# Optimization experiments

Hardware: AMD Instinct MI355X
Metric: run time of the kernel (lower is better)

## Reference

```python
"""Hybrid YOCO-style conditioned decoder trunk: gated-DeltaNet self-decoder layers followed by differential-attention cross-decoder layers that all read one shared K/V.

Inputs:  x (BATCH, SEQ, D_MODEL) float32 residual stream, c (BATCH, D_MODEL) float32 per-sequence conditioning vector, plus all weights.
Output:  (BATCH, SEQ, D_MODEL) float32.
"""
import math
import jax, jax.numpy as jnp
from jax import lax

D_MODEL = 1024
BATCH = 2
SEQ = 16384
DEPTH = 2

N_A_LAYERS = DEPTH // 2
N_B_LAYERS = DEPTH - N_A_LAYERS
GDN_HEADS = D_MODEL // 128
GDN_DK = 128
GDN_DV = 128
CONV_K = 4
CHUNK = 64
GDN_HK = GDN_HEADS * GDN_DK
GDN_HV = GDN_HEADS * GDN_DV
GDN_IN = 2 * GDN_HK + 2 * GDN_HV + 2 * GDN_HEADS
DIFF_HEADS = D_MODEL // 256
DIFF_DH = 128
DIFF_QW = DIFF_HEADS * 2 * DIFF_DH
DIFF_VW = DIFF_HEADS * 2 * DIFF_DH
ROT_DIM = DIFF_DH // 4
ROPE_THETA = 500000.0
Q_BLOCK = 128
D_FF = 4 * D_MODEL
EPS = 1e-6


def rmsnorm(x, g):
    xf = x.astype(jnp.float32)
    y = xf * lax.rsqrt(jnp.mean(xf * xf, axis=-1, keepdims=True) + EPS)
    return (y * g.astype(jnp.float32)).astype(x.dtype)


def modulate(x, g, shift, scale):
    return rmsnorm(x, g) * (1 + scale[:, None, :]) + shift[:, None, :]


def l2norm(x):
    xf = x.astype(jnp.float32)
    return (xf * lax.rsqrt(jnp.sum(xf * xf, axis=-1, keepdims=True) + EPS)).astype(x.dtype)


def causal_conv_silu(x, w):
    K = w.shape[0]
    S = x.shape[1]
    xp = jnp.pad(x, ((0, 0), (K - 1, 0), (0, 0)))
    y = xp[:, 0:S] * w[0]
    for j in range(1, K):
        y = y + xp[:, j:j + S] * w[j]
    return jax.nn.silu(y)


def gated_delta_rule(q, k, v, g, beta):
    """Chunked gated delta rule. q,k (B,S,H,DK) l2-normalised; v (B,S,H,DV); g (B,S,H) log-decay; beta (B,S,H).
    S_t = a_t (I - b_t k_t k_t^T) S_{t-1} + b_t k_t v_t^T ; o_t = S_t^T q_t / sqrt(DK)."""
    f32 = jnp.float32
    B, S, H, DK = q.shape
    DV = v.shape[-1]
    N = S // CHUNK

    def chunks(t):
        return t.astype(f32).reshape(B, N, CHUNK, H, -1).transpose(0, 3, 1, 2, 4)

    qc = chunks(q) * (DK ** -0.5)
    kc = chunks(k)
    vc = chunks(v)
    gc = g.astype(f32).reshape(B, N, CHUNK, H).transpose(0, 3, 1, 2)
    bc = beta.astype(f32).reshape(B, N, CHUNK, H).transpose(0, 3, 1, 2)
    gcum = jnp.cumsum(gc, axis=-1)
    idx = jnp.arange(CHUNK)
    incl = idx[:, None] >= idx[None, :]
    strict = idx[:, None] > idx[None, :]
    gdiff = gcum[..., :, None] - gcum[..., None, :]
    decay = jnp.where(incl, jnp.exp(jnp.where(incl, gdiff, 0.0)), 0.0)
    kb = kc * bc[..., None]
    a_mat = jnp.where(strict, jnp.einsum('bhnik,bhnjk->bhnij', kb, kc) * decay, 0.0)
    eye = jnp.eye(CHUNK, dtype=f32)
    rhs = jnp.concatenate([vc * bc[..., None], kb * jnp.exp(gcum)[..., None]], axis=-1)
    sol = lax.linalg.triangular_solve(eye + a_mat, rhs, left_side=True, lower=True, unit_diagonal=True)
    u = sol[..., :DV]
    w = sol[..., DV:]
    qk = jnp.einsum('bhnik,bhnjk->bhnij', qc, kc) * decay
    qg = qc * jnp.exp(gcum)[..., None]
    kdec = kc * jnp.exp(gcum[..., -1:] - gcum)[..., None]
    glast = jnp.exp(gcum[..., -1])
    xs = tuple(jnp.moveaxis(t, 2, 0) for t in (qg, qk, u, w, kdec, glast))

    def step(state, inp):
        qg_i, qk_i, u_i, w_i, kd_i, gl_i = inp
        v_new = u_i - jnp.einsum('bhck,bhkv->bhcv', w_i, state)
        o_i = jnp.einsum('bhck,bhkv->bhcv', qg_i, state) + jnp.einsum('bhij,bhjv->bhiv', qk_i, v_new)
        state = state * gl_i[..., None, None] + jnp.einsum('bhck,bhcv->bhkv', kd_i, v_new)
        return state, o_i

    s0 = jnp.zeros((B, H, DK, DV), f32)
    _, o = lax.scan(step, s0, xs)
    return o.transpose(1, 0, 3, 2, 4).reshape(B, S, H, DV)


def gated_deltanet(h, w_in, conv_w, a_log, dt_bias, out_g, w_out):
    B, S, _ = h.shape
    proj = h @ w_in
    qkv = causal_conv_silu(proj[..., :2 * GDN_HK + GDN_HV], conv_w)
    q = qkv[..., :GDN_HK].reshape(B, S, GDN_HEADS, GDN_DK)
    k = qkv[..., GDN_HK:2 * GDN_HK].reshape(B, S, GDN_HEADS, GDN_DK)
    v = qkv[..., 2 * GDN_HK:].reshape(B, S, GDN_HEADS, GDN_DV)
    off = 2 * GDN_HK + GDN_HV
    z = proj[..., off:off + GDN_HV].reshape(B, S, GDN_HEADS, GDN_DV)
    a = proj[..., off + GDN_HV:off + GDN_HV + GDN_HEADS]
    b = proj[..., off + GDN_HV + GDN_HEADS:]
    g = -jnp.exp(a_log.astype(jnp.float32)) * jax.nn.softplus(a.astype(jnp.float32) + dt_bias.astype(jnp.float32))
    beta = jax.nn.sigmoid(b.astype(jnp.float32))
    o = gated_delta_rule(l2norm(q), l2norm(k), v, g, beta).astype(h.dtype)
    o = rmsnorm(o, out_g) * jax.nn.silu(z)
    return o.reshape(B, S, GDN_HV) @ w_out


def rope_tables(S):
    pos = jnp.arange(S, dtype=jnp.float32)
    inv_freq = ROPE_THETA ** (-jnp.arange(0, ROT_DIM, 2, dtype=jnp.float32) / ROT_DIM)
    freqs = pos[:, None] * inv_freq[None, :]
    return jnp.cos(freqs), jnp.sin(freqs)


def partial_rope(x, cos, sin):
    half = ROT_DIM // 2
    xf = x.astype(jnp.float32)
    x1 = xf[..., :half]
    x2 = xf[..., half:ROT_DIM]
    c = cos[None, :, None, None, :]
    s = sin[None, :, None, None, :]
    out = jnp.concatenate([x1 * c - x2 * s, x2 * c + x1 * s, xf[..., ROT_DIM:]], axis=-1)
    return out.astype(x.dtype)


def diff_attention(q, k, v, lam):
    """Causal differential attention swept over 128-query blocks.
    q,k (B,S,H,2,d); v (B,S,H,2d); out = (softmax(q1 k1^T) - lam softmax(q2 k2^T)) v."""
    B, S, H, _, DH = q.shape
    nb = S // Q_BLOCK
    qb = q.reshape(B, nb, Q_BLOCK, H, 2, DH).transpose(1, 0, 3, 4, 2, 5)
    kt = k.transpose(0, 2, 3, 1, 4)
    vt = v.transpose(0, 2, 1, 3)
    kpos = jnp.arange(S)
    scale = DH ** -0.5

    def block(args):
        i, qi = args
        s = jnp.einsum('bhmqd,bhmkd->bhmqk', qi, kt).astype(jnp.float32) * scale
        qpos = i * Q_BLOCK + jnp.arange(Q_BLOCK)
        s = jnp.where(kpos[None, :] <= qpos[:, None], s, -jnp.inf)
        p = jax.nn.softmax(s, axis=-1)
        a = p[:, :, 0] - lam * p[:, :, 1]
        return jnp.einsum('bhqk,bhkv->bhqv', a.astype(v.dtype), vt)

    o = lax.map(block, (jnp.arange(nb), qb))
    return o.transpose(1, 0, 3, 2, 4).reshape(B, S, H, 2 * DH)


def diff_attn_layer(h, k, v, w_q, lam_params, subln_g, w_out, lam_init, cos, sin):
    B, S, _ = h.shape
    q = (h @ w_q).reshape(B, S, DIFF_HEADS, 2, DIFF_DH)
    q = partial_rope(q, cos, sin)
    lp = lam_params.astype(jnp.float32)
    lam = jnp.exp(jnp.sum(lp[0] * lp[1])) - jnp.exp(jnp.sum(lp[2] * lp[3])) + lam_init
    o = diff_attention(q, k, v, lam)
    o = rmsnorm(o, subln_g) * (1.0 - lam_init)
    return o.reshape(B, S, DIFF_VW) @ w_out


def sqrelu_mlp(h, w1, w2):
    return jnp.square(jax.nn.relu(h @ w1)) @ w2


def setup_inputs(seed: int = 0) -> dict:
    key = jax.random.key(seed)
    ks = jax.random.split(key, 32)
    D = D_MODEL

    def nrm(k, shape, scale):
        return jax.random.normal(k, shape, jnp.float32) * scale

    dt = jnp.exp(jax.random.uniform(ks[8], (N_A_LAYERS, GDN_HEADS), jnp.float32) * (math.log(0.1) - math.log(0.001)) + math.log(0.001))
    return {
        "x": nrm(ks[0], (BATCH, SEQ, D), 1.0),
        "c": nrm(ks[1], (BATCH, D), 1.0),
        "mod_w": nrm(ks[2], (DEPTH, D, 6 * D), 0.5 * D ** -0.5),
        "mod_b": nrm(ks[3], (DEPTH, 6 * D), 0.02),
        "norm_mix_g": 1.0 + nrm(ks[4], (DEPTH, D), 0.02),
        "norm_mlp_g": 1.0 + nrm(ks[5], (DEPTH, D), 0.02),
        "a_w_in": nrm(ks[6], (N_A_LAYERS, D, GDN_IN), D ** -0.5),
        "a_conv_w": nrm(ks[7], (N_A_LAYERS, CONV_K, 2 * GDN_HK + GDN_HV), CONV_K ** -0.5),
        "a_log": jnp.log(jax.random.uniform(ks[9], (N_A_LAYERS, GDN_HEADS), jnp.float32, 1.0, 16.0)),
        "a_dt_bias": dt + jnp.log(-jnp.expm1(-dt)),
        "a_out_norm_g": 1.0 + nrm(ks[10], (N_A_LAYERS, GDN_DV), 0.02),
        "a_w_out": nrm(ks[11], (N_A_LAYERS, GDN_HV, D), GDN_HV ** -0.5),
        "kv_mod_w": nrm(ks[12], (D, 2 * D), 0.5 * D ** -0.5),
        "kv_mod_b": nrm(ks[13], (2 * D,), 0.02),
        "kv_norm_g": 1.0 + nrm(ks[14], (D,), 0.02),
        "kv_w": nrm(ks[15], (D, DIFF_HEADS * 2 * DIFF_DH + DIFF_VW), D ** -0.5),
        "b_w_q": nrm(ks[16], (N_B_LAYERS, D, DIFF_QW), D ** -0.5),
        "b_lambda": nrm(ks[17], (N_B_LAYERS, 4, DIFF_DH), 0.1),
        "b_subln_g": 1.0 + nrm(ks[18], (N_B_LAYERS, 2 * DIFF_DH), 0.02),
        "b_w_out": nrm(ks[19], (N_B_LAYERS, DIFF_VW, D), DIFF_VW ** -0.5),
        "mlp_w1": nrm(ks[20], (DEPTH, D, D_FF), D ** -0.5),
        "mlp_w2": nrm(ks[21], (DEPTH, D_FF, D), D_FF ** -0.5),
        "final_g": 1.0 + nrm(ks[22], (D,), 0.02),
    }


def reference(x, c, mod_w, mod_b, norm_mix_g, norm_mlp_g, a_w_in, a_conv_w, a_log, a_dt_bias, a_out_norm_g, a_w_out,
              kv_mod_w, kv_mod_b, kv_norm_g, kv_w, b_w_q, b_lambda, b_subln_g, b_w_out, mlp_w1, mlp_w2, final_g):
    B, S, D = x.shape
    cs = jax.nn.silu(c)
    cos, sin = rope_tables(S)
    k_sh = None
    v_sh = None
    for l in range(DEPTH):
        mod = cs @ mod_w[l] + mod_b[l]
        sh1, sc1, gt1, sh2, sc2, gt2 = jnp.split(mod, 6, axis=-1)
        if l < N_A_LAYERS:
            h = modulate(x, norm_mix_g[l], sh1, sc1)
            y = gated_deltanet(h, a_w_in[l], a_conv_w[l], a_log[l], a_dt_bias[l], a_out_norm_g[l], a_w_out[l])
        else:
            if l == N_A_LAYERS:
                kv_sh_shift, kv_sh_scale = jnp.split(cs @ kv_mod_w + kv_mod_b, 2, axis=-1)
                kv = modulate(x, kv_norm_g, kv_sh_shift, kv_sh_scale) @ kv_w
                k_sh = partial_rope(kv[..., :DIFF_HEADS * 2 * DIFF_DH].reshape(B, S, DIFF_HEADS, 2, DIFF_DH), cos, sin)
                v_sh = kv[..., DIFF_HEADS * 2 * DIFF_DH:].reshape(B, S, DIFF_HEADS, 2 * DIFF_DH)
            j = l - N_A_LAYERS
            lam_init = 0.8 - 0.6 * math.exp(-0.3 * l)
            h = modulate(x, norm_mix_g[l], sh1, sc1)
            y = diff_attn_layer(h, k_sh, v_sh, b_w_q[j], b_lambda[j], b_subln_g[j], b_w_out[j], lam_init, cos, sin)
        x = x + gt1[:, None, :] * y
        h = modulate(x, norm_mlp_g[l], sh2, sc2)
        x = x + gt2[:, None, :] * sqrelu_mlp(h, mlp_w1[l], mlp_w2[l])
    return rmsnorm(x, final_g)
```

## Files before the change

kernel.hip:

```cpp
#include <hip/hip_runtime.h>
#include <hip/hip_bf16.h>
#include <hip/hip_cooperative_groups.h>
#include <cstdio>
#include <cstdint>
namespace cg = cooperative_groups;
#ifndef MK_SINGLE
#define MK_SINGLE 1
#endif
typedef _Float16 h16x8 __attribute__((ext_vector_type(8)));
typedef _Float16 h16x2 __attribute__((ext_vector_type(2)));
typedef float mf32x4 __attribute__((ext_vector_type(4)));
typedef float mf32x16 __attribute__((ext_vector_type(16)));
template <class A, class B> __device__ __forceinline__ mf32x4 MFMA16(A a, B b, mf32x4 c, int = 0, int = 0, int = 0) { return __builtin_amdgcn_mfma_f32_16x16x32_f16(__builtin_bit_cast(h16x8, a), __builtin_bit_cast(h16x8, b), c, 0, 0, 0); }
typedef __bf16 bf16x2_t __attribute__((ext_vector_type(2)));
typedef short sh16x8 __attribute__((ext_vector_type(8)));
template <class A, class B> __device__ __forceinline__ mf32x4 MFMA16B(A a, B b, mf32x4 c, int = 0, int = 0, int = 0) { return __builtin_amdgcn_mfma_f32_16x16x32_bf16(__builtin_bit_cast(sh16x8, a), __builtin_bit_cast(sh16x8, b), c, 0, 0, 0); }
template <class A, class B> __device__ __forceinline__ mf32x16 MFMA32B(A a, B b, mf32x16 c, int = 0, int = 0, int = 0) { return __builtin_amdgcn_mfma_f32_32x32x16_bf16(__builtin_bit_cast(sh16x8, a), __builtin_bit_cast(sh16x8, b), c, 0, 0, 0); }
__device__ __forceinline__ unsigned pkbf(float lo, float hi) { bf16x2_t v = {(__bf16)lo, (__bf16)hi}; return __builtin_bit_cast(unsigned, v); }
__device__ __forceinline__ unsigned pkf16(float lo, float hi) { h16x2 v = {(_Float16)lo, (_Float16)hi}; return __builtin_bit_cast(unsigned, v); }
template <class A, class B> __device__ __forceinline__ mf32x16 MFMA32(A a, B b, mf32x16 c, int = 0, int = 0, int = 0) { return __builtin_amdgcn_mfma_f32_32x32x16_f16(__builtin_bit_cast(h16x8, a), __builtin_bit_cast(h16x8, b), c, 0, 0, 0); }
namespace pg8 {
#define PG8_LAS __attribute__((address_space(3)))
typedef unsigned short bf16_t;
typedef short bf16x8 __attribute__((ext_vector_type(8)));
typedef float f32x4 __attribute__((ext_vector_type(4)));
typedef unsigned u32x4 __attribute__((ext_vector_type(4)));
constexpr int BM = 256, BK = 64, HALF = 128, HTB = HALF * BK * 2  , STAGE_BYTES = 8 * HTB, NXCD = 8, WGM = 8;

__host__ __device__ __forceinline__ int lds_byte(int r, int c) { const int st = (r >> 4) * 2 + (c >> 5), rr = r & 15, cc = c & 31, ob = rr * 64 + cc * 2; return st * 1024 + (ob ^ (((ob >> 9) & 1) << 5)); }
__host__ __device__ __forceinline__ void stage_rc(int b, int& R, int& C) { const int st = b / 1024, sb = b % 1024, swz = sb ^ (((sb >> 9) & 1) << 5); R = (st >> 1) * 16 + swz / 64; C = (st & 1) * 32 + (swz % 64) / 2; }
__host__ __device__ __forceinline__ int perm32(int rho) { const int n = rho >> 4, i = rho & 15; return 8 * (i >> 2) + 4 * n + (i & 3); }

struct Unit { int pm, pn; };
struct Gemm { const bf16_t* A; const bf16_t* Bt; int M, N, K; };

struct StaticOrder {
    int nM, nN, nwg, G, c;
    __host__ __device__ void init(int M, int N, int G_, int c_) { nM = M / BM; nN = N / BM; nwg = nM * nN; G = G_; c = c_; }
    __host__ __device__ bool next(int i, Unit& u) const {
        const long L = (long)i * G + c; if (L >= nwg) return false;
        int wgid = (int)L; { const int q = nwg / NXCD, r = nwg % NXCD, xcd = wgid % NXCD, off = wgid / NXCD; wgid = (xcd < r ? xcd * (q + 1) : r * (q + 1) + (xcd - r) * q) + off; }
        const int nig = WGM * nN, gid = wgid / nig, fm = gid * WGM, gsz = (nM - fm) < WGM ? (nM - fm) : WGM;
// ... 176 lines not shown
                    if (act == 1) {
#pragma unroll
                        for (int e = 0; e < 4; ++e) { float a = fmaxf(v0[e], 0.f), b = fmaxf(v1[e], 0.f); v0[e] = a * a; v1[e] = b * b; } }
                    u32x4 w; if (f16out) { w.x = pkf16(v0[0], v0[1]); w.y = pkf16(v0[2], v0[3]); w.z = pkf16(v1[0], v1[1]); w.w = pkf16(v1[2], v1[3]); }
                    else { w.x = cvt_pk_bf16(v0[0], v0[1]); w.y = cvt_pk_bf16(v0[2], v0[3]); w.z = cvt_pk_bf16(v1[0], v1[1]); w.w = cvt_pk_bf16(v1[2], v1[3]); }
                    *(u32x4*)(rowp + bj * HALF) = w; } }
    }
};
struct EpiResid {
    static constexpr bool PERM = false, AFTER_DRAIN = false;
    const float* base; float* out; const float* gate; int gstride;
    __device__ __forceinline__ void operator()(const f32x4 (&acc)[2][2][4][2], const Unit& u, int wr, int wc, int fr, int fq) const {
        const int row0 = u.pm * BM + wr * 64 + fr; const int col0 = u.pn * BM + wc * 32 + 4 * fq;
        const float* gp = gate + (size_t)(u.pm >= 64 ? gstride : 0) + col0;
#pragma unroll
        for (int bj = 0; bj < 2; ++bj)
#pragma unroll
            for (int n = 0; n < 2; ++n) { const f32x4 gv = *(const f32x4*)(gp + bj * HALF + n * 16);
#pragma unroll
                for (int ai = 0; ai < 2; ++ai)
#pragma unroll
                    for (int m = 0; m < 4; ++m) { const size_t off = (size_t)(row0 + ai * HALF + m * 16) * 1024 + col0 + bj * HALF + n * 16;
                        const f32x4 bs = *(const f32x4*)(base + off); *(f32x4*)(out + off) = bs + gv * acc[ai][bj][m][n]; } }
    }
};
struct EpiRope {
    static constexpr bool PERM = false, AFTER_DRAIN = false;
    bf16_t* dstK; bf16_t* dstV; const float* cs; const float* sn; int nrope;
    __device__ __forceinline__ void operator()(const f32x4 (&acc)[2][2][4][2], const Unit& u, int wr, int wc, int fr_, int fq_) const {
        int fr = fr_, fq = fq_; asm volatile("" : "+v"(fr), "+v"(fq));
        const int b = u.pm >> 6, s0 = (u.pm & 63) * 256; const bool rope = u.pn < nrope; const int head = rope ? u.pn : u.pn - nrope;
        bf16_t* dst = rope ? dstK : dstV;
#pragma unroll
        for (int ai = 0; ai < 2; ++ai)
#pragma unroll
            for (int m = 0; m < 4; ++m) { const int srow = s0 + ai * HALF + wr * 64 + m * 16 + fr;
                f32x4 c4 = {1.f, 1.f, 1.f, 1.f}, s4 = {0.f, 0.f, 0.f, 0.f};
                if (rope && wc == 0) { c4 = *(const f32x4*)(cs + (size_t)srow * 16 + 4 * fq); s4 = *(const f32x4*)(sn + (size_t)srow * 16 + 4 * fq); }
#pragma unroll
                for (int bj = 0; bj < 2; ++bj) { bf16_t* bp = dst + ((size_t)((b * 4 + head) * 2 + bj) * 16384 + srow) * 128 + wc * 32 + 4 * fq;
                    f32x4 v0 = acc[ai][bj][m][0], v1 = acc[ai][bj][m][1];
                    if (rope && wc == 0) { const f32x4 o0 = v0 * c4 - v1 * s4, o1 = v1 * c4 + v0 * s4; v0 = o0; v1 = o1; }
                    u32x2 w0, w1; w0.x = cvt_pk_bf16(v0[0], v0[1]); w0.y = cvt_pk_bf16(v0[2], v0[3]); w1.x = cvt_pk_bf16(v1[0], v1[1]); w1.y = cvt_pk_bf16(v1[2], v1[3]);
                    *(u32x2*)bp = w0; *(u32x2*)(bp + 16) = w1; }
                asm volatile("" ::: "memory"); }
    }
// ... 322 lines not shown
            part[(wave * 2 + 0) * 64 + lane] = a0; part[(wave * 2 + 1) * 64 + lane] = a1;
            __syncthreads();
            if (tid < 128) { const int b = tid >> 6, c = tid & 63; float s = 0.f;
#pragma unroll
                for (int w = 0; w < 8; ++w) s += part[(w * 2 + b) * 64 + c];
                outp[b * ostride + n0 + c] = s + bias[n0 + c]; }
            __syncthreads();
        }
    }
}

__device__ __forceinline__ float reduce16_to_lane(const float (&acc)[16], int lane) {
    float r[8], s4[4], t2[2];
#pragma unroll
    for (int i = 0; i < 8; ++i) { const bool hi = lane & 1; const float keep = hi ? acc[2 * i + 1] : acc[2 * i], send = hi ? acc[2 * i] : acc[2 * i + 1]; r[i] = keep + __shfl_xor(send, 1); }
#pragma unroll
    for (int i = 0; i < 4; ++i) { const bool hi = lane & 2; const float keep = hi ? r[2 * i + 1] : r[2 * i], send = hi ? r[2 * i] : r[2 * i + 1]; s4[i] = keep + __shfl_xor(send, 2); }
#pragma unroll
    for (int i = 0; i < 2; ++i) { const bool hi = lane & 4; const float keep = hi ? s4[2 * i + 1] : s4[2 * i], send = hi ? s4[2 * i] : s4[2 * i + 1]; t2[i] = keep + __shfl_xor(send, 4); }
    const bool hi = lane & 8; float u = (hi ? t2[1] : t2[0]) + __shfl_xor(hi ? t2[0] : t2[1], 8);
    u += __shfl_xor(u, 16); u += __shfl_xor(u, 32);
    return u;
}
template <bool AB>
__device__ __forceinline__ void modulate_phase(const Params& p, LAS unsigned char* lds, const float* src, const float* g, const float* shift, const float* scale, int bstride,
                                               bf16_t* dst, int wg, int G, int tid) {
    const int wave = tid >> 6, lane = tid & 63, gw = wg * 8 + wave, NGW = G * 8;
    LAS float* wab = (LAS float*)lds;
    if (AB) {
        const float* win = p.in[6];
        for (int idx = tid; idx < 16384; idx += 512) { const int k = idx >> 4, c = idx & 15; wab[c * 1024 + k] = win[(size_t)k * 4112 + 4096 + c]; }
        __syncthreads();
    }
    for (int b = 0; b < 2; ++b) {
        f32x4 gs[4], sh[4];
#pragma unroll
        for (int j = 0; j < 4; ++j) { const int c = 4 * lane + 256 * j; const f32x4 gv = *(const f32x4*)(g + c), sc = *(const f32x4*)(scale + b * bstride + c); gs[j] = gv * (sc + 1.f); sh[j] = *(const f32x4*)(shift + b * bstride + c); }
        for (int m = b * SEQ + gw; m < (b + 1) * SEQ; m += 2 * NGW) {
            const int m1 = (m + NGW < (b + 1) * SEQ) ? m + NGW : m;
            const f32x4* xr0 = (const f32x4*)(src + (size_t)m * DM) + lane; const f32x4* xr1 = (const f32x4*)(src + (size_t)m1 * DM) + lane;
            f32x4 v0[4], v1[4]; float s0 = 0.f, s1 = 0.f;
#pragma unroll
            for (int j = 0; j < 4; ++j) { v0[j] = xr0[64 * j]; v1[j] = xr1[64 * j]; }
#pragma unroll
            for (int j = 0; j < 4; ++j) { s0 += (v0[j].x * v0[j].x + v0[j].y * v0[j].y) + (v0[j].z * v0[j].z + v0[j].w * v0[j].w); s1 += (v1[j].x * v1[j].x + v1[j].y * v1[j].y) + (v1[j].z * v1[j].z + v1[j].w * v1[j].w); }
            const float rstd0 = rsqrtf(wave_sum(s0) * (1.f / DM) + EPSN), rstd1 = rsqrtf(wave_sum(s1) * (1.f / DM) + EPSN);
            u32x2* o0 = (u32x2*)(dst + (size_t)m * DM) + lane; u32x2* o1 = (u32x2*)(dst + (size_t)m1 * DM) + lane;
#pragma unroll
            for (int j = 0; j < 4; ++j) { v0[j] = v0[j] * rstd0 * gs[j] + sh[j]; v1[j] = v1[j] * rstd1 * gs[j] + sh[j];
                u32x2 w; w.x = pkbf(v0[j].x, v0[j].y); w.y = pkbf(v0[j].z, v0[j].w); o0[64 * j] = w; w.x = pkbf(v1[j].x, v1[j].y); w.y = pkbf(v1[j].z, v1[j].w); o1[64 * j] = w; }
            if (AB) {
                asm volatile("" ::: "memory");
                float acc0[16], acc1[16];
#pragma unroll
                for (int c = 0; c < 16; ++c) { float a0 = 0.f, a1 = 0.f;
#pragma unroll
                    for (int j = 0; j < 4; ++j) { const f32x4 w = *(const LAS f32x4*)(wab + c * 1024 + 4 * lane + 256 * j);
                        a0 += (v0[j].x * w.x + v0[j].y * w.y) + (v0[j].z * w.z + v0[j].w * w.w); a1 += (v1[j].x * w.x + v1[j].y * w.y) + (v1[j].z * w.z + v1[j].w * w.w); }
                    acc0[c] = a0; acc1[c] = a1; }
                const float u0 = reduce16_to_lane(acc0, lane), u1 = reduce16_to_lane(acc1, lane);
                if (lane < 16) { const int hl = lane & 7;
                    if (lane < 8) { const float al = -expf(p.in[8][hl]), db = p.in[9][hl];
                        const float x0 = u0 + db, x1 = u1 + db;
                        ((float*)(p.ws + WS_G))[(size_t)m * 8 + hl] = al * (fmaxf(x0, 0.f) + log1pf(expf(-fabsf(x0))));
                        ((float*)(p.ws + WS_G))[(size_t)m1 * 8 + hl] = al * (fmaxf(x1, 0.f) + log1pf(expf(-fabsf(x1))));
                    } else {
                        ((float*)(p.ws + WS_BETA))[(size_t)m * 8 + hl] = 1.f / (1.f + expf(-u0));
                        ((float*)(p.ws + WS_BETA))[(size_t)m1 * 8 + hl] = 1.f / (1.f + expf(-u1));
                    } }
            }
        }
    }
}
__device__ __forceinline__ void modulate2_phase(const float* src, const float* g1, const float* shift1, const float* scale1, int bs1, bf16_t* dst1,
                                                const float* g2, const float* shift2, const float* scale2, int bs2, bf16_t* dst2, int wg, int G, int tid) {
    const int wave = tid >> 6, lane = tid & 63, gw = wg * 8 + wave, NGW = G * 8;
    for (int b = 0; b < 2; ++b) {
        f32x4 gs1[4], sh1[4], gs2[4], sh2[4];
#pragma unroll
        for (int j = 0; j < 4; ++j) { const int c = 4 * lane + 256 * j;
            gs1[j] = *(const f32x4*)(g1 + c) * (*(const f32x4*)(scale1 + b * bs1 + c) + 1.f); sh1[j] = *(const f32x4*)(shift1 + b * bs1 + c);
            gs2[j] = *(const f32x4*)(g2 + c) * (*(const f32x4*)(scale2 + b * bs2 + c) + 1.f); sh2[j] = *(const f32x4*)(shift2 + b * bs2 + c); }
        for (int m = b * SEQ + gw; m < (b + 1) * SEQ; m += NGW) {
            const f32x4* xr = (const f32x4*)(src + (size_t)m * DM) + lane;
            f32x4 v[4]; float s = 0.f;
#pragma unroll
            for (int j = 0; j < 4; ++j) { v[j] = xr[64 * j]; s += (v[j].x * v[j].x + v[j].y * v[j].y) + (v[j].z * v[j].z + v[j].w * v[j].w); }
            const float rstd = rsqrtf(wave_sum(s) * (1.f / DM) + EPSN);
            u32x2* o1 = (u32x2*)(dst1 + (size_t)m * DM) + lane; u32x2* o2 = (u32x2*)(dst2 + (size_t)m * DM) + lane;
#pragma unroll
            for (int j = 0; j < 4; ++j) { const f32x4 xn = v[j] * rstd; const f32x4 a = xn * gs1[j] + sh1[j], c2 = xn * gs2[j] + sh2[j];
                u32x2 w; w.x = pkbf(a.x, a.y); w.y = pkbf(a.z, a.w); o1[64 * j] = w; w.x = pkbf(c2.x, c2.y); w.y = pkbf(c2.z, c2.w); o2[64 * j] = w; }
        }
    }
}
__device__ __forceinline__ void gate_phase(const float* o, const bf16_t* proj, const float* outg, bf16_t* dst, int wg, int G, int tid) {
    const int wave = tid >> 6, lane = tid & 63, gw = wg * 8 + wave, NGW = G * 8;
    const f32x4 gv = *(const f32x4*)(outg + ((4 * lane) & 127));
    for (int m = gw; m < TT; m += NGW) {
        const f32x4* xr = (const f32x4*)(o + (size_t)m * DM) + lane; const u32x2* zr = (const u32x2*)(proj + (size_t)m * 4096 + 3072) + lane;
        u32x2* o8 = (u32x2*)(dst + (size_t)m * DM) + lane;
#pragma unroll
        for (int j = 0; j < 4; ++j) { const f32x4 v = xr[64 * j]; const u32x2 zz = zr[64 * j];
            float s = (v.x * v.x + v.y * v.y) + (v.z * v.z + v.w * v.w);
#pragma unroll
            for (int ofs = 1; ofs < 32; ofs <<= 1) s += __shfl_xor(s, ofs);
            const float rstd = rsqrtf(s * (1.f / 128.f) + EPSN);
            const f32x4 r = v * rstd * gv;
            u32x2 w; w.x = pkbf(r.x * siluf(bflo(zz.x)), r.y * siluf(bfhi(zz.x))); w.y = pkbf(r.z * siluf(bflo(zz.y)), r.w * siluf(bfhi(zz.y))); o8[64 * j] = w; }
    }
}
__device__ __forceinline__ void combine_phase(const Params& p, const bf16_t* O, bf16_t* dst, int wg, int G, int tid) {
    const int wave = tid >> 6, lane = tid & 63, gw = wg * 8 + wave, NGW = G * 8;
    const float lam_init = 0.8f - 0.6f * 0.7408182206817179f;
    const float* lp = p.in[17];
    float d1 = lp[lane] * lp[128 + lane] + lp[64 + lane] * lp[192 + lane], d2 = lp[256 + lane] * lp[384 + lane] + lp[320 + lane] * lp[448 + lane];
    const float lam = expf(wave_sum(d1)) - expf(wave_sum(d2)) + lam_init;
    const f32x4 gv = *(const f32x4*)(p.in[18] + 4 * lane) * (1.f - lam_init);
    for (int m = gw; m < TT; m += NGW) {
        const u32x2* a = (const u32x2*)(O + (size_t)m * DM) + lane; const u32x2* b = (const u32x2*)(O + (size_t)(TT + m) * DM) + lane;
        u32x2* o8 = (u32x2*)(dst + (size_t)m * DM) + lane;
#pragma unroll
        for (int j = 0; j < 4; ++j) { const u32x2 x1 = a[64 * j], x2 = b[64 * j];
            f32x4 v = {bblo(x1.x) - lam * bblo(x2.x), bbhi(x1.x) - lam * bbhi(x2.x), bblo(x1.y) - lam * bblo(x2.y), bbhi(x1.y) - lam * bbhi(x2.y)};
            const float s = wave_sum((v.x * v.x + v.y * v.y) + (v.z * v.z + v.w * v.w));
            const float rstd = rsqrtf(s * (1.f / 256.f) + EPSN);
            v = v * rstd * gv; u32x2 w; w.x = pkbf(v.x, v.y); w.y = pkbf(v.z, v.w); o8[64 * j] = w; }
    }
}
__device__ __forceinline__ void final_phase(float* x, const float* g, int wg, int G, int tid) {
    const int wave = tid >> 6, lane = tid & 63, gw = wg * 8 + wave, NGW = G * 8;
    f32x4 gs[4];
#pragma unroll
    for (int j = 0; j < 4; ++j) gs[j] = *(const f32x4*)(g + 4 * lane + 256 * j);
    for (int m = gw; m < TT; m += NGW) {
        f32x4* xr = (f32x4*)(x + (size_t)m * DM) + lane; f32x4 v[4]; float s = 0.f;
#pragma unroll
        for (int j = 0; j < 4; ++j) { v[j] = xr[64 * j]; s += (v[j].x * v[j].x + v[j].y * v[j].y) + (v[j].z * v[j].z + v[j].w * v[j].w); }
        const float rstd = rsqrtf(wave_sum(s) * (1.f / DM) + EPSN);
#pragma unroll
        for (int j = 0; j < 4; ++j) xr[64 * j] = v[j] * rstd * gs[j];
    }
}

template <int J> __device__ __forceinline__ void solve_load(f32x4 (&a)[16], const LAS float* AT) {
#pragma unroll
    for (int ib = (J + 1) / 4; ib < 16; ++ib) a[ib] = *(const LAS f32x4*)(AT + J * 68 + 4 * ib);
}
template <int J> __device__ __forceinline__ void solve_step(float (&x)[64], const f32x4 (&cur)[16], const LAS float* AT) {
    if constexpr (J < 63) {
        f32x4 nxt[16];
        if constexpr (J + 1 < 63) solve_load<J + 1>(nxt, AT);
#pragma unroll
        for (int ib = (J + 1) / 4; ib < 16; ++ib) {
#pragma unroll
            for (int e = 0; e < 4; ++e) { if (4 * ib + e > J) x[4 * ib + e] -= cur[ib][e] * x[J]; } }
        __builtin_amdgcn_sched_barrier(0);
        solve_step<J + 1>(x, nxt, AT);
    }
}
template <int J0, int J1> __device__ __forceinline__ void solve_range(float (&x)[64], const LAS float* AT) {
    f32x4 cur[16]; solve_load<J0>(cur, AT); solve_step<J0>(x, cur, AT);
}
constexpr int L_AT = 0, L_QS = 17408, L_KN = 34816, L_KF = 52224, L_VF = 84992, L_GC = 117760, L_BT = 118016, L_EG = 118272;
// ... 199 lines not shown
            const f32x4 vn = (f32x4){bflo(uw.x), bfhi(uw.x), bflo(uw.y), bfhi(uw.y)} - acc;
            { u32x2 pv = {cvtpk(vn[0], vn[1]), cvtpk(vn[2], vn[3])}; *(LAS u32x2*)(XV + (w >> 1) * 1024 + lane * 16 + (w & 1) * 8) = pv; }
            SC_BAR();
            bf16x8 Vb[2];
#pragma unroll
            for (int k2 = 0; k2 < 2; ++k2) Vb[k2] = *(const LAS bf16x8*)(XV + k2 * 1024 + lane * 16);
            S0 = S0 * gl; S1 = S1 * gl;
#pragma unroll
            for (int k2 = 0; k2 < 2; ++k2) { oa = MFMA16(QKf[k2], Vb[k2], oa); S0 = MFMA16(KDf[0][k2], Vb[k2], S0); S1 = MFMA16(KDf[1][k2], Vb[k2], S1); }
            *(LAS bf16x8*)(XS + w * 1024 + lane * 16) = pack8(S0, S1);
            { const size_t t0 = (size_t)b * SEQ + (size_t)(q * 64 + n) * 64; float* op = O + (t0 + 16 * w + 4 * fq) * DM + h * 128 + dv0 + fr;
#pragma unroll
              for (int e = 0; e < 4; ++e) op[e * DM] = oa[e]; }
            SC_BAR();
        }
        if (q < 3) { st[(2 * w) * 64] = S0; st[(2 * w + 1) * 64] = S1; }
    }
#undef SC_BAR
}

__device__ __forceinline__ void attn_phase(const Params& p, char* lds, int wg, int G) {
    using bf = att::bf16;
    const bf* Qb = (const bf*)(p.ws + WS_BIG); const bf* Kb = (const bf*)(p.ws + WS_BIG + 64 * MiB); const bf* Vb = (const bf*)(p.ws + WS_BIG + 128 * MiB);
    bf* Ob = (bf*)(p.ws + WS_O);
    constexpr int TOTAL = 1024;
    auto mkref = [&](int L, int pass) {
        int hidx, x;
        if ((G & 7) == 0) { const int xcd = L & 7, k = L >> 3; hidx = (k >> 5) * 8 + xcd; x = k & 31; } else { hidx = L >> 5; x = L & 31; }
        const int qb = pass ? x : 63 - x,     bh = hidx >> 2, m = (hidx >> 1) & 1, vh = hidx & 1, b = bh >> 2, h = bh & 3;
        att::BlockRef<bf, bf> r;
        r.Q = Qb + ((size_t)(bh * 2 + m) * SEQ + (size_t)qb * 256) * 128; r.K = Kb + (size_t)(bh * 2 + m) * SEQ * 128; r.V = Vb + (size_t)(bh * 2 + vh) * SEQ * 128;
        r.O = Ob + ((size_t)m * TT + (size_t)b * SEQ + (size_t)qb * 256) * DM + h * 256 + vh * 128; r.P0 = qb * 256;
        return r; };
    int L = wg; if (L >= TOTAL) return;
    int pass = 0;
    att::BlockRef<bf, bf> cur = mkref(L, 0);
    att::Seam<bf> S;
    int Wv = 1 << 30, skv = SEQ; asm volatile("" : "+s"(Wv), "+s"(skv));
    att::causal_swa_prime<bf, bf>(cur, Wv, lds, S);
    for (;;) {
        const bool more_pass = pass == 0, more_item = L + G < TOTAL, last = !more_pass && !more_item;
        int passn = pass + 1, Ln = L;
        if (!more_pass) { passn = 0; Ln = more_item ? L + G : L; }
        const att::BlockRef<bf, bf> nxt = last ? cur : mkref(Ln, passn);
        att::causal_swa_block<bf, bf>(cur, nxt, skv, Wv, lds, S);
        if (last) break;
        cur = nxt; pass = passn; L = Ln;
// ... 75 lines not shown
    asm volatile("" : "+s"(pq)); Params q = *pq; return q;
#else
    return p;
#endif
}
__global__ void __launch_bounds__(512, 2) mega(Params p) {
    extern __shared__ __attribute__((aligned(16))) unsigned char lds_raw[];
    LAS unsigned char* lds = (LAS unsigned char*)lds_raw;
    const int tid0 = threadIdx.x, wg0 = blockIdx.x, G0 = gridDim.x, ph_lo = p.ph_lo, ph_hi = p.ph_hi;
    if (tid0 < 8) ((LAS unsigned*)(lds + LDS_BARST))[tid0] = 0u;
    __syncthreads();
    XcdBarrier bar; bar.bar = nullptr; bar.x = 0; bar.st = nullptr;
    if (ph_hi - ph_lo > 1) bar = xcd_barrier_post((unsigned*)(load_params(p).ws + WS_BARW), (volatile LAS unsigned*)(lds + LDS_BARST));
    if (ph_lo < -1000) cg::this_grid().sync();
#ifndef PHMASK
#define PHMASK 0xFFFFFFFFu
#endif
#define PHSEL(k) (1)
#ifndef REPMASK
#define REPMASK 0u
#endif
#define REPSEL(k) (0)
#define PH_BEGIN(k) if (PHSEL(k) && ph_lo <= (k) && (k) < ph_hi) for (int rep_ = 0; rep_ < 1 + REPSEL(k); ++rep_) { int tid = tid0, wg = wg0, G = G0; asm volatile("" : "+v"(tid), "+s"(wg), "+s"(G)); Params q = load_params(p); unsigned char* ws = q.ws; \
        float* modv = (float*)(ws + WS_MOD); float* kvmod = (float*)(ws + WS_KVMOD); bf16_t* HB = (bf16_t*)(ws + WS_HB); bf16_t* HB2 = (bf16_t*)(ws + WS_HB2); bf16_t* HB3 = (bf16_t*)(ws + WS_HB3); \
        bf16_t* BIG = (bf16_t*)(ws + WS_BIG); bf16_t* H0 = (bf16_t*)q.out; (void)modv; (void)kvmod; (void)HB; (void)HB2; (void)HB3; (void)BIG; (void)H0; (void)tid;
#define PH_END(k) } do { if (ph_lo <= (k) && (k) + 1 < ph_hi) { xcd_barrier(bar); } } while (0)
    PH_BEGIN(0) p0_prologue(q, lds, wg, G, tid); PH_END(0);
    PH_BEGIN(1) modulate_phase<true>(q, lds, q.in[0], q.in[4], modv + 0 * 1024, modv + 1 * 1024, 6144, H0, wg, G, tid); PH_END(1);
    PH_BEGIN(2) pg8::Gemm g{H0, (const bf16_t*)(ws + WS_WIN), TT, 4096, 1024}; pg8::StaticOrder S; S.init(TT, 4096, G, wg); pg8::EpiStoreBf16 E{BIG, 4096, 0, 1};
            pg8::gemm_phase<pg8::EpiStoreBf16, pg8::StaticOrder, true, true>(lds, g, S, E); PH_END(2);
    PH_BEGIN(3) prep_phase(q, lds, 0, wg, G, (1024 - wg + G - 1) / G, tid); PH_END(3);
#define GDN_STAGE(ph, k) PH_BEGIN(ph) if (wg < 128) { scan_phase(q, lds, (k) - 1, wg, tid); __syncthreads(); } \
        if (G == 256) { if (wg < 128) prep_phase(q, lds, (k), 896 + wg, 1, 1, tid); else prep_phase(q, lds, (k), (wg - 128) * 7, 1, 7, tid); } \
        else prep_phase(q, lds, (k), wg, G, (1024 - wg + G - 1) / G, tid); PH_END(ph);
    GDN_STAGE(4, 1)
    GDN_STAGE(5, 2)
    GDN_STAGE(6, 3)
    PH_BEGIN(7) if (wg < 128) scan_phase(q, lds, 3, wg, tid); if (G <= 128) __syncthreads(); if (wg >= 128 || G <= 128) p0_weights(q, lds, 1, G <= 128 ? wg : wg - 128, G <= 128 ? G : G - 128, tid); PH_END(7);
    PH_BEGIN(8) gate_phase(q.out, BIG, q.in[10], HB, wg, G, tid); PH_END(8);
    PH_BEGIN(9) pg8::Gemm g{HB, (const bf16_t*)(ws + WS_WAO), TT, 1024, 1024}; pg8::StaticOrder S; S.init(TT, 1024, G, wg); pg8::EpiResid E{q.in[0], q.out, modv + 2 * 1024, 6144};
            pg8::gemm_phase<pg8::EpiResid, pg8::StaticOrder, true, true>(lds, g, S, E); PH_END(9);
#define MLP_PHASES(l, pb) \
    PH_BEGIN(pb) float* mv = modv + (l) * 2 * 6144; modulate_phase<false>(q, lds, q.out, q.in[5] + (l) * 1024, mv + 3 * 1024, mv + 4 * 1024, 6144, HB, wg, G, tid); PH_END(pb); \
    PH_BEGIN(pb + 1) pg8::Gemm g{HB, (const bf16_t*)(ws + WS_W1 + (size_t)(l) * 16 * MiB), TT, 4096, 1024}; pg8::StaticOrder S; S.init(TT, 4096, G, wg); pg8::EpiStoreBf16 E{BIG, 4096, 1, 0}; \
            pg8::gemm_phase<pg8::EpiStoreBf16, pg8::StaticOrder, true, true>(lds, g, S, E); PH_END(pb + 1); \
    PH_BEGIN(pb + 2) float* mv = modv + (l) * 2 * 6144; pg8::Gemm g{BIG, (const bf16_t*)(ws + WS_W2 + (size_t)(l) * 16 * MiB), TT, 1024, 4096}; pg8::StaticOrder S; S.init(TT, 1024, G, wg); pg8::EpiResid E{q.out, q.out, mv + 5 * 1024, 6144}; \
            pg8::gemm_phase<pg8::EpiResid, pg8::StaticOrder, true, true>(lds, g, S, E); PH_END(pb + 2);
    MLP_PHASES(0, 10)
    PH_BEGIN(13) modulate2_phase(q.out, q.in[14], kvmod, kvmod + 1024, 2048, HB2, q.in[4] + 1024, modv + 2 * 6144, modv + 2 * 6144 + 1024, 6144, HB, wg, G, tid); PH_END(13);
    PH_BEGIN(14) const float* rc = (const float*)(ws + WS_ROPEC); const float* rs = (const float*)(ws + WS_ROPES);
        { pg8::Gemm g{HB2, (const bf16_t*)(ws + WS_WKV), TT, 2048, 1024}; pg8::StaticOrder S; S.init(TT, 2048, G, wg); pg8::EpiRope E{BIG + 32 * MiB, BIG + 64 * MiB, rc, rs, 4};
          pg8::gemm_phase<pg8::EpiRope, pg8::StaticOrder, true, true>(lds, g, S, E); }
        __syncthreads();
        { unsigned char* ws2 = ws; int wg2 = wg, G2 = G; asm volatile("" : "+s"(ws2), "+s"(wg2), "+s"(G2)); const float* rc2 = (const float*)(ws2 + WS_ROPEC); const float* rs2 = (const float*)(ws2 + WS_ROPES); bf16_t* Q2 = (bf16_t*)(ws2 + WS_BIG);
          pg8::Gemm g{(const bf16_t*)(ws2 + WS_HB), (const bf16_t*)(ws2 + WS_WQ), TT, 1024, 1024}; pg8::StaticOrder S; S.init(TT, 1024, G2, wg2); pg8::EpiRope E{Q2, Q2, rc2, rs2, 4};
          pg8::gemm_phase<pg8::EpiRope, pg8::StaticOrder, true, true>(lds, g, S, E); } PH_END(14);
    PH_BEGIN(15) attn_phase(q, (char*)lds_raw, wg, G); PH_END(15);
    PH_BEGIN(16) combine_phase(q, (const bf16_t*)(ws + WS_O), HB3, wg, G, tid); PH_END(16);
    PH_BEGIN(17) pg8::Gemm g{HB3, (const bf16_t*)(ws + WS_WBO), TT, 1024, 1024}; pg8::StaticOrder S; S.init(TT, 1024, G, wg); pg8::EpiResid E{q.out, q.out, modv + 2 * 6144 + 2 * 1024, 6144};
        pg8::gemm_phase<pg8::EpiResid, pg8::StaticOrder, true, true>(lds, g, S, E); PH_END(17);
    MLP_PHASES(1, 18)
    PH_BEGIN(21) final_phase(q.out, q.in[22], wg, G, tid); }
#undef PH_BEGIN
#undef PH_END
}

extern "C" void kernel_launch(void* const* d_in, const int* in_sizes, int n_in, void* d_out, int out_size, void* d_ws, size_t ws_size, hipStream_t stream) {
    static int grid = 0;
    if (grid == 0) {
        if (n_in != 23 || out_size != TT * DM || ws_size < WS_END) { fprintf(stderr, "kernel_launch: unexpected shapes n_in %d out %d ws %zu\n", n_in, out_size, ws_size); grid = -1; return; }
        int dev = 0, cus = 0, per_cu = 0;
        (void)hipGetDevice(&dev); (void)hipDeviceGetAttribute(&cus, hipDeviceAttributeMultiprocessorCount, dev);
        if (hipFuncSetAttribute((const void*)mega, hipFuncAttributeMaxDynamicSharedMemorySize, LDS_BYTES) != hipSuccess) { fprintf(stderr, "kernel_launch: hipFuncSetAttribute failed\n"); grid = -1; return; }
        if (hipOccupancyMaxActiveBlocksPerMultiprocessor(&per_cu, (const void*)mega, 512, LDS_BYTES) != hipSuccess || per_cu < 1) { fprintf(stderr, "kernel_launch: occupancy query says %d\n", per_cu); per_cu = 1; }
        (void)hipGetLastError();
        grid = cus * 1;
        if (grid <= 0) grid = 256;
    }
    if (grid < 0) return;
    Params p{};
    for (int i = 0; i < 23; ++i) p.in[i] = (const float*)d_in[i];
    p.out = (float*)d_out; p.ws = (unsigned char*)d_ws;
#if MK_SINGLE
    if (hipMemsetAsync((unsigned char*)d_ws + WS_BARW, 0, XCD_BAR_WORDS * 4, stream) != hipSuccess) { fprintf(stderr, "kernel_launch: memset of the barrier words failed\n"); return; }
    p.ph_lo = 0; p.ph_hi = NPH;
// ... 8 lines not shown
```

Baseline: 5.461 ms.

## Store residual stream in fp16 workspace and remap scratch buffers onto output

New measurement: 5.287 ms. -3.2%, faster.

```diff
diff --git a/kernel.hip b/kernel.hip
--- a/kernel.hip
+++ b/kernel.hip
@@ -18,6 +18,8 @@
 template <class A, class B> __device__ __forceinline__ mf32x16 MFMA32B(A a, B b, mf32x16 c, int = 0, int = 0, int = 0) { return __builtin_amdgcn_mfma_f32_32x32x16_bf16(__builtin_bit_cast(sh16x8, a), __builtin_bit_cast(sh16x8, b), c, 0, 0, 0); }
 __device__ __forceinline__ unsigned pkbf(float lo, float hi) { bf16x2_t v = {(__bf16)lo, (__bf16)hi}; return __builtin_bit_cast(unsigned, v); }
 __device__ __forceinline__ unsigned pkf16(float lo, float hi) { h16x2 v = {(_Float16)lo, (_Float16)hi}; return __builtin_bit_cast(unsigned, v); }
+__device__ __forceinline__ float f16lo(unsigned w) { return (float)__builtin_bit_cast(h16x2, w)[0]; }
+__device__ __forceinline__ float f16hi(unsigned w) { return (float)__builtin_bit_cast(h16x2, w)[1]; }
 template <class A, class B> __device__ __forceinline__ mf32x16 MFMA32(A a, B b, mf32x16 c, int = 0, int = 0, int = 0) { return __builtin_amdgcn_mfma_f32_32x32x16_f16(__builtin_bit_cast(h16x8, a), __builtin_bit_cast(h16x8, b), c, 0, 0, 0); }
 namespace pg8 {
 #define PG8_LAS __attribute__((address_space(3)))
@@ -240,6 +242,39 @@
 #pragma unroll
                     for (int m = 0; m < 4; ++m) { const size_t off = (size_t)(row0 + ai * HALF + m * 16) * 1024 + col0 + bj * HALF + n * 16;
                         const f32x4 bs = *(const f32x4*)(base + off); *(f32x4*)(out + off) = bs + gv * acc[ai][bj][m][n]; } }
+    }
+};
+template <bool BASE_F32> struct EpiResidS {
+    static constexpr bool PERM = false, AFTER_DRAIN = false;
+    const void* base; bf16_t* out; const float* gate; int gstride;
+    __device__ __forceinline__ void operator()(const f32x4 (&acc)[2][2][4][2], const Unit& u, int wr, int wc, int fr_, int fq_) const {
+        int fr = fr_, fq = fq_; asm volatile("" : "+v"(fr), "+v"(fq));
+        const int row0 = u.pm * BM + wr * 64 + fr; const int col0 = u.pn * BM + wc * 32 + 4 * fq;
+        const float* gp = gate + (size_t)(u.pm >= 64 ? gstride : 0) + col0;
+        f32x4 gv[2][2];
+#pragma unroll
+        for (int bj = 0; bj < 2; ++bj)
+#pragma unroll
+            for (int n = 0; n < 2; ++n) gv[bj][n] = *(const f32x4*)(gp + bj * HALF + n * 16);
+#pragma unroll
+        for (int ai = 0; ai < 2; ++ai) { f32x4 bs[4][2][2];
+#pragma unroll
+            for (int m = 0; m < 4; ++m)
+#pragma unroll
+                for (int bj = 0; bj < 2; ++bj)
+#pragma unroll
+                    for (int n = 0; n < 2; ++n) { const size_t off = (size_t)(row0 + ai * HALF + m * 16) * 1024 + col0 + bj * HALF + n * 16;
+                        if (BASE_F32) bs[m][bj][n] = *(const f32x4*)((const float*)base + off);
+                        else { const u32x2 t = *(const u32x2*)((const bf16_t*)base + off); bs[m][bj][n] = (f32x4){f16lo(t.x), f16hi(t.x), f16lo(t.y), f16hi(t.y)}; } }
+            asm volatile("" ::: "memory");
+#pragma unroll
+            for (int m = 0; m < 4; ++m)
+#pragma unroll
+                for (int bj = 0; bj < 2; ++bj)
+#pragma unroll
+                    for (int n = 0; n < 2; ++n) { const size_t off = (size_t)(row0 + ai * HALF + m * 16) * 1024 + col0 + bj * HALF + n * 16;
+                        const f32x4 o = bs[m][bj][n] + gv[bj][n] * acc[ai][bj][m][n]; u32x2 w; w.x = pkf16(o[0], o[1]); w.y = pkf16(o[2], o[3]); *(u32x2*)(out + off) = w; }
+            asm volatile("" ::: "memory"); }
     }
 };
 struct EpiRope {
@@ -608,8 +643,8 @@
     u += __shfl_xor(u, 16); u += __shfl_xor(u, 32);
     return u;
 }
-template <bool AB>
-__device__ __forceinline__ void modulate_phase(const Params& p, LAS unsigned char* lds, const float* src, const float* g, const float* shift, const float* scale, int bstride,
+template <bool AB, bool SRC16>
+__device__ __forceinline__ void modulate_phase(const Params& p, LAS unsigned char* lds, const void* src, const float* g, const float* shift, const float* scale, int bstride,
                                                bf16_t* dst, int wg, int G, int tid) {
     const int wave = tid >> 6, lane = tid & 63, gw = wg * 8 + wave, NGW = G * 8;
     LAS float* wab = (LAS float*)lds;
@@ -624,10 +659,13 @@
         for (int j = 0; j < 4; ++j) { const int c = 4 * lane + 256 * j; const f32x4 gv = *(const f32x4*)(g + c), sc = *(const f32x4*)(scale + b * bstride + c); gs[j] = gv * (sc + 1.f); sh[j] = *(const f32x4*)(shift + b * bstride + c); }
         for (int m = b * SEQ + gw; m < (b + 1) * SEQ; m += 2 * NGW) {
             const int m1 = (m + NGW < (b + 1) * SEQ) ? m + NGW : m;
-            const f32x4* xr0 = (const f32x4*)(src + (size_t)m * DM) + lane; const f32x4* xr1 = (const f32x4*)(src + (size_t)m1 * DM) + lane;
             f32x4 v0[4], v1[4]; float s0 = 0.f, s1 = 0.f;
-#pragma unroll
-            for (int j = 0; j < 4; ++j) { v0[j] = xr0[64 * j]; v1[j] = xr1[64 * j]; }
+            if (SRC16) { const u32x2* xr0 = (const u32x2*)((const bf16_t*)src + (size_t)m * DM) + lane; const u32x2* xr1 = (const u32x2*)((const bf16_t*)src + (size_t)m1 * DM) + lane;
+#pragma unroll
+                for (int j = 0; j < 4; ++j) { const u32x2 a = xr0[64 * j], c2 = xr1[64 * j]; v0[j] = (f32x4){f16lo(a.x), f16hi(a.x), f16lo(a.y), f16hi(a.y)}; v1[j] = (f32x4){f16lo(c2.x), f16hi(c2.x), f16lo(c2.y), f16hi(c2.y)}; } }
+            else { const f32x4* xr0 = (const f32x4*)((const float*)src + (size_t)m * DM) + lane; const f32x4* xr1 = (const f32x4*)((const float*)src + (size_t)m1 * DM) + lane;
+#pragma unroll
+                for (int j = 0; j < 4; ++j) { v0[j] = xr0[64 * j]; v1[j] = xr1[64 * j]; } }
 #pragma unroll
             for (int j = 0; j < 4; ++j) { s0 += (v0[j].x * v0[j].x + v0[j].y * v0[j].y) + (v0[j].z * v0[j].z + v0[j].w * v0[j].w); s1 += (v1[j].x * v1[j].x + v1[j].y * v1[j].y) + (v1[j].z * v1[j].z + v1[j].w * v1[j].w); }
             const float rstd0 = rsqrtf(wave_sum(s0) * (1.f / DM) + EPSN), rstd1 = rsqrtf(wave_sum(s1) * (1.f / DM) + EPSN);
@@ -658,7 +696,7 @@
         }
     }
 }
-__device__ __forceinline__ void modulate2_phase(const float* src, const float* g1, const float* shift1, const float* scale1, int bs1, bf16_t* dst1,
+__device__ __forceinline__ void modulate2_phase(const bf16_t* src, const float* g1, const float* shift1, const float* scale1, int bs1, bf16_t* dst1,
                                                 const float* g2, const float* shift2, const float* scale2, int bs2, bf16_t* dst2, int wg, int G, int tid) {
     const int wave = tid >> 6, lane = tid & 63, gw = wg * 8 + wave, NGW = G * 8;
     for (int b = 0; b < 2; ++b) {
@@ -668,10 +706,10 @@
             gs1[j] = *(const f32x4*)(g1 + c) * (*(const f32x4*)(scale1 + b * bs1 + c) + 1.f); sh1[j] = *(const f32x4*)(shift1 + b * bs1 + c);
             gs2[j] = *(const f32x4*)(g2 + c) * (*(const f32x4*)(scale2 + b * bs2 + c) + 1.f); sh2[j] = *(const f32x4*)(shift2 + b * bs2 + c); }
         for (int m = b * SEQ + gw; m < (b + 1) * SEQ; m += NGW) {
-            const f32x4* xr = (const f32x4*)(src + (size_t)m * DM) + lane;
+            const u32x2* xr = (const u32x2*)(src + (size_t)m * DM) + lane;
             f32x4 v[4]; float s = 0.f;
 #pragma unroll
-            for (int j = 0; j < 4; ++j) { v[j] = xr[64 * j]; s += (v[j].x * v[j].x + v[j].y * v[j].y) + (v[j].z * v[j].z + v[j].w * v[j].w); }
+            for (int j = 0; j < 4; ++j) { const u32x2 t = xr[64 * j]; v[j] = (f32x4){f16lo(t.x), f16hi(t.x), f16lo(t.y), f16hi(t.y)}; s += (v[j].x * v[j].x + v[j].y * v[j].y) + (v[j].z * v[j].z + v[j].w * v[j].w); }
             const float rstd = rsqrtf(wave_sum(s) * (1.f / DM) + EPSN);
             u32x2* o1 = (u32x2*)(dst1 + (size_t)m * DM) + lane; u32x2* o2 = (u32x2*)(dst2 + (size_t)m * DM) + lane;
 #pragma unroll
@@ -714,18 +752,18 @@
             v = v * rstd * gv; u32x2 w; w.x = pkbf(v.x, v.y); w.y = pkbf(v.z, v.w); o8[64 * j] = w; }
     }
 }
-__device__ __forceinline__ void final_phase(float* x, const float* g, int wg, int G, int tid) {
+__device__ __forceinline__ void final_phase(const bf16_t* xs, float* out, const float* g, int wg, int G, int tid) {
     const int wave = tid >> 6, lane = tid & 63, gw = wg * 8 + wave, NGW = G * 8;
     f32x4 gs[4];
 #pragma unroll
     for (int j = 0; j < 4; ++j) gs[j] = *(const f32x4*)(g + 4 * lane + 256 * j);
     for (int m = gw; m < TT; m += NGW) {
-        f32x4* xr = (f32x4*)(x + (size_t)m * DM) + lane; f32x4 v[4]; float s = 0.f;
-#pragma unroll
-        for (int j = 0; j < 4; ++j) { v[j] = xr[64 * j]; s += (v[j].x * v[j].x + v[j].y * v[j].y) + (v[j].z * v[j].z + v[j].w * v[j].w); }
+        const u32x2* xr = (const u32x2*)(xs + (size_t)m * DM) + lane; f32x4* orow = (f32x4*)(out + (size_t)m * DM) + lane; f32x4 v[4]; float s = 0.f;
+#pragma unroll
+        for (int j = 0; j < 4; ++j) { const u32x2 t = xr[64 * j]; v[j] = (f32x4){f16lo(t.x), f16hi(t.x), f16lo(t.y), f16hi(t.y)}; s += (v[j].x * v[j].x + v[j].y * v[j].y) + (v[j].z * v[j].z + v[j].w * v[j].w); }
         const float rstd = rsqrtf(wave_sum(s) * (1.f / DM) + EPSN);
 #pragma unroll
-        for (int j = 0; j < 4; ++j) xr[64 * j] = v[j] * rstd * gs[j];
+        for (int j = 0; j < 4; ++j) orow[64 * j] = v[j] * rstd * gs[j];
     }
 }
 
@@ -971,7 +1009,7 @@
 __device__ __forceinline__ void attn_phase(const Params& p, char* lds, int wg, int G) {
     using bf = att::bf16;
     const bf* Qb = (const bf*)(p.ws + WS_BIG); const bf* Kb = (const bf*)(p.ws + WS_BIG + 64 * MiB); const bf* Vb = (const bf*)(p.ws + WS_BIG + 128 * MiB);
-    bf* Ob = (bf*)(p.ws + WS_O);
+    bf* Ob = (bf*)p.out;
     constexpr int TOTAL = 1024;
     auto mkref = [&](int L, int pass) {
         int hidx, x;
@@ -1093,11 +1131,11 @@
 #endif
 #define REPSEL(k) (0)
 #define PH_BEGIN(k) if (PHSEL(k) && ph_lo <= (k) && (k) < ph_hi) for (int rep_ = 0; rep_ < 1 + REPSEL(k); ++rep_) { int tid = tid0, wg = wg0, G = G0; asm volatile("" : "+v"(tid), "+s"(wg), "+s"(G)); Params q = load_params(p); unsigned char* ws = q.ws; \
-        float* modv = (float*)(ws + WS_MOD); float* kvmod = (float*)(ws + WS_KVMOD); bf16_t* HB = (bf16_t*)(ws + WS_HB); bf16_t* HB2 = (bf16_t*)(ws + WS_HB2); bf16_t* HB3 = (bf16_t*)(ws + WS_HB3); \
+        float* modv = (float*)(ws + WS_MOD); float* kvmod = (float*)(ws + WS_KVMOD); bf16_t* HB = (bf16_t*)q.out; bf16_t* HB2 = (bf16_t*)((unsigned char*)q.out + 64 * MiB); bf16_t* HB3 = (bf16_t*)(ws + WS_HB3); bf16_t* STR = (bf16_t*)(ws + WS_HB); bf16_t* HBX = (bf16_t*)(ws + WS_HB2); (void)STR; (void)HBX; \
         bf16_t* BIG = (bf16_t*)(ws + WS_BIG); bf16_t* H0 = (bf16_t*)q.out; (void)modv; (void)kvmod; (void)HB; (void)HB2; (void)HB3; (void)BIG; (void)H0; (void)tid;
 #define PH_END(k) } do { if (ph_lo <= (k) && (k) + 1 < ph_hi) { xcd_barrier(bar); } } while (0)
     PH_BEGIN(0) p0_prologue(q, lds, wg, G, tid); PH_END(0);
-    PH_BEGIN(1) modulate_phase<true>(q, lds, q.in[0], q.in[4], modv + 0 * 1024, modv + 1 * 1024, 6144, H0, wg, G, tid); PH_END(1);
+    PH_BEGIN(1) modulate_phase<true, false>(q, lds, q.in[0], q.in[4], modv + 0 * 1024, modv + 1 * 1024, 6144, H0, wg, G, tid); PH_END(1);
     PH_BEGIN(2) pg8::Gemm g{H0, (const bf16_t*)(ws + WS_WIN), TT, 4096, 1024}; pg8::StaticOrder S; S.init(TT, 4096, G, wg); pg8::EpiStoreBf16 E{BIG, 4096, 0, 1};
             pg8::gemm_phase<pg8::EpiStoreBf16, pg8::StaticOrder, true, true>(lds, g, S, E); PH_END(2);
     PH_BEGIN(3) prep_phase(q, lds, 0, wg, G, (1024 - wg + G - 1) / G, tid); PH_END(3);
@@ -1108,30 +1146,30 @@
     GDN_STAGE(5, 2)
     GDN_STAGE(6, 3)
     PH_BEGIN(7) if (wg < 128) scan_phase(q, lds, 3, wg, tid); if (G <= 128) __syncthreads(); if (wg >= 128 || G <= 128) p0_weights(q, lds, 1, G <= 128 ? wg : wg - 128, G <= 128 ? G : G - 128, tid); PH_END(7);
-    PH_BEGIN(8) gate_phase(q.out, BIG, q.in[10], HB, wg, G, tid); PH_END(8);
-    PH_BEGIN(9) pg8::Gemm g{HB, (const bf16_t*)(ws + WS_WAO), TT, 1024, 1024}; pg8::StaticOrder S; S.init(TT, 1024, G, wg); pg8::EpiResid E{q.in[0], q.out, modv + 2 * 1024, 6144};
-            pg8::gemm_phase<pg8::EpiResid, pg8::StaticOrder, true, true>(lds, g, S, E); PH_END(9);
+    PH_BEGIN(8) gate_phase(q.out, BIG, q.in[10], HBX, wg, G, tid); PH_END(8);
+    PH_BEGIN(9) pg8::Gemm g{HBX, (const bf16_t*)(ws + WS_WAO), TT, 1024, 1024}; pg8::StaticOrder S; S.init(TT, 1024, G, wg); pg8::EpiResidS<true> E{q.in[0], STR, modv + 2 * 1024, 6144};
+            pg8::gemm_phase<pg8::EpiResidS<true>, pg8::StaticOrder, true, true>(lds, g, S, E); PH_END(9);
 #define MLP_PHASES(l, pb) \
-    PH_BEGIN(pb) float* mv = modv + (l) * 2 * 6144; modulate_phase<false>(q, lds, q.out, q.in[5] + (l) * 1024, mv + 3 * 1024, mv + 4 * 1024, 6144, HB, wg, G, tid); PH_END(pb); \
+    PH_BEGIN(pb) float* mv = modv + (l) * 2 * 6144; modulate_phase<false, true>(q, lds, STR, q.in[5] + (l) * 1024, mv + 3 * 1024, mv + 4 * 1024, 6144, HB, wg, G, tid); PH_END(pb); \
     PH_BEGIN(pb + 1) pg8::Gemm g{HB, (const bf16_t*)(ws + WS_W1 + (size_t)(l) * 16 * MiB), TT, 4096, 1024}; pg8::StaticOrder S; S.init(TT, 4096, G, wg); pg8::EpiStoreBf16 E{BIG, 4096, 1, 0}; \
             pg8::gemm_phase<pg8::EpiStoreBf16, pg8::StaticOrder, true, true>(lds, g, S, E); PH_END(pb + 1); \
-    PH_BEGIN(pb + 2) float* mv = modv + (l) * 2 * 6144; pg8::Gemm g{BIG, (const bf16_t*)(ws + WS_W2 + (size_t)(l) * 16 * MiB), TT, 1024, 4096}; pg8::StaticOrder S; S.init(TT, 1024, G, wg); pg8::EpiResid E{q.out, q.out, mv + 5 * 1024, 6144}; \
-            pg8::gemm_phase<pg8::EpiResid, pg8::StaticOrder, true, true>(lds, g, S, E); PH_END(pb + 2);
+    PH_BEGIN(pb + 2) float* mv = modv + (l) * 2 * 6144; pg8::Gemm g{BIG, (const bf16_t*)(ws + WS_W2 + (size_t)(l) * 16 * MiB), TT, 1024, 4096}; pg8::StaticOrder S; S.init(TT, 1024, G, wg); pg8::EpiResidS<false> E{STR, STR, mv + 5 * 1024, 6144}; \
+            pg8::gemm_phase<pg8::EpiResidS<false>, pg8::StaticOrder, true, true>(lds, g, S, E); PH_END(pb + 2);
     MLP_PHASES(0, 10)
-    PH_BEGIN(13) modulate2_phase(q.out, q.in[14], kvmod, kvmod + 1024, 2048, HB2, q.in[4] + 1024, modv + 2 * 6144, modv + 2 * 6144 + 1024, 6144, HB, wg, G, tid); PH_END(13);
+    PH_BEGIN(13) modulate2_phase(STR, q.in[14], kvmod, kvmod + 1024, 2048, HB2, q.in[4] + 1024, modv + 2 * 6144, modv + 2 * 6144 + 1024, 6144, HB, wg, G, tid); PH_END(13);
     PH_BEGIN(14) const float* rc = (const float*)(ws + WS_ROPEC); const float* rs = (const float*)(ws + WS_ROPES);
         { pg8::Gemm g{HB2, (const bf16_t*)(ws + WS_WKV), TT, 2048, 1024}; pg8::StaticOrder S; S.init(TT, 2048, G, wg); pg8::EpiRope E{BIG + 32 * MiB, BIG + 64 * MiB, rc, rs, 4};
           pg8::gemm_phase<pg8::EpiRope, pg8::StaticOrder, true, true>(lds, g, S, E); }
         __syncthreads();
         { unsigned char* ws2 = ws; int wg2 = wg, G2 = G; asm volatile("" : "+s"(ws2), "+s"(wg2), "+s"(G2)); const float* rc2 = (const float*)(ws2 + WS_ROPEC); const float* rs2 = (const float*)(ws2 + WS_ROPES); bf16_t* Q2 = (bf16_t*)(ws2 + WS_BIG);
-          pg8::Gemm g{(const bf16_t*)(ws2 + WS_HB), (const bf16_t*)(ws2 + WS_WQ), TT, 1024, 1024}; pg8::StaticOrder S; S.init(TT, 1024, G2, wg2); pg8::EpiRope E{Q2, Q2, rc2, rs2, 4};
+          const bf16_t* HBq = HB; asm volatile("" : "+s"(HBq)); pg8::Gemm g{HBq, (const bf16_t*)(ws2 + WS_WQ), TT, 1024, 1024}; pg8::StaticOrder S; S.init(TT, 1024, G2, wg2); pg8::EpiRope E{Q2, Q2, rc2, rs2, 4};
           pg8::gemm_phase<pg8::EpiRope, pg8::StaticOrder, true, true>(lds, g, S, E); } PH_END(14);
     PH_BEGIN(15) attn_phase(q, (char*)lds_raw, wg, G); PH_END(15);
-    PH_BEGIN(16) combine_phase(q, (const bf16_t*)(ws + WS_O), HB3, wg, G, tid); PH_END(16);
-    PH_BEGIN(17) pg8::Gemm g{HB3, (const bf16_t*)(ws + WS_WBO), TT, 1024, 1024}; pg8::StaticOrder S; S.init(TT, 1024, G, wg); pg8::EpiResid E{q.out, q.out, modv + 2 * 6144 + 2 * 1024, 6144};
-        pg8::gemm_phase<pg8::EpiResid, pg8::StaticOrder, true, true>(lds, g, S, E); PH_END(17);
+    PH_BEGIN(16) combine_phase(q, (const bf16_t*)q.out, HB3, wg, G, tid); PH_END(16);
+    PH_BEGIN(17) pg8::Gemm g{HB3, (const bf16_t*)(ws + WS_WBO), TT, 1024, 1024}; pg8::StaticOrder S; S.init(TT, 1024, G, wg); pg8::EpiResidS<false> E{STR, STR, modv + 2 * 6144 + 2 * 1024, 6144};
+        pg8::gemm_phase<pg8::EpiResidS<false>, pg8::StaticOrder, true, true>(lds, g, S, E); PH_END(17);
     MLP_PHASES(1, 18)
-    PH_BEGIN(21) final_phase(q.out, q.in[22], wg, G, tid); }
+    PH_BEGIN(21) final_phase(STR, q.out, q.in[22], wg, G, tid); }
 #undef PH_BEGIN
 #undef PH_END
 }
```
